# Optimization experiments

Hardware: AMD Instinct MI355X
Metric: run time of the kernel (lower is better)

Reference implementation:

```python
"""Hybrid post-norm (DeepNorm) decoder layer with parallel head groups.

Each layer runs three sub-layers. Each one reads the current residual stream, which the
previous LayerNorm has already normalised, and updates it as x <- LN(alpha*x + f(x)).
  1. Hybrid token mixer. One combined input projection D -> [pool | lru_x | lru_gate] feeds
     two parallel head groups, each half of the mixing width:
       A: multi-scale causal pooling, 4 channel groups with trailing windows 2/4/8/16
          (cumulative-sum form), mean minus token, per-group linear map, per-channel scale.
       B: Griffin recurrent branch. Width-4 causal depthwise conv, then RG-LRU
          (block-diagonal gates, associative scan), multiplied by a GeLU gate branch.
     The head-group outputs are concatenated and passed through one output projection.
  2. 4-head cross-attention from every position into 256 fixed memory tokens.
  3. Squared-ReLU MLP (hidden 4*D).
Inputs:  x (BATCH, SEQ, D_MODEL), mem (BATCH, 256, D_MODEL), per-layer params stacked on a DEPTH axis.
Output:  (BATCH, SEQ, D_MODEL).
"""
import jax, jax.numpy as jnp
from jax import lax

D_MODEL = 2048
BATCH = 4
SEQ = 4096
DEPTH = 1

MIX_WIDTH = D_MODEL
POOL_WIDTH = MIX_WIDTH // 2
LRU_WIDTH = MIX_WIDTH - POOL_WIDTH
POOL_WINDOWS = (2, 4, 8, 16)
N_POOL_GROUPS = len(POOL_WINDOWS)
POOL_GROUP = POOL_WIDTH // N_POOL_GROUPS
LRU_HEADS = 8
LRU_HEAD_DIM = LRU_WIDTH // LRU_HEADS
CONV_WIDTH = 4
LRU_C = 8.0
N_MEM = 256
XATTN_HEADS = 4
XATTN_HEAD_DIM = D_MODEL // XATTN_HEADS
D_FF = 4 * D_MODEL
LN_EPS = 1e-5
DEEPNORM_ALPHA = (2.0 * DEPTH) ** 0.25
DEEPNORM_BETA = (8.0 * DEPTH) ** -0.25


def layer_norm(x, g, b):
    xf = x.astype(jnp.float32)
    mu = jnp.mean(xf, axis=-1, keepdims=True)
    var = jnp.mean(jnp.square(xf - mu), axis=-1, keepdims=True)
    y = (xf - mu) * lax.rsqrt(var + LN_EPS)
    return (y * g.astype(jnp.float32) + b.astype(jnp.float32)).astype(x.dtype)


def multiscale_pool(u, w_pool, b_pool, pool_scale):
    B, S, _ = u.shape
    uf = u.astype(jnp.float32).reshape(B, S, N_POOL_GROUPS, POOL_GROUP)
    csum = jnp.cumsum(uf, axis=1)
    t = jnp.arange(S)
    means = []
    for g, w in enumerate(POOL_WINDOWS):
        c = csum[:, :, g]
        c_prev = jnp.pad(c, ((0, 0), (w, 0), (0, 0)))[:, :S]
        cnt = jnp.minimum(t + 1, w).astype(jnp.float32)[None, :, None]
        means.append((c - c_prev) / cnt)
    mixed = (jnp.stack(means, axis=2) - uf).astype(u.dtype)
    y = jnp.einsum('bsgc,gcd->bsgd', mixed, w_pool) + b_pool
    return y.reshape(B, S, POOL_WIDTH) * pool_scale


def causal_depthwise_conv(x, w, b):
    S = x.shape[1]
    xp = jnp.pad(x, ((0, 0), (CONV_WIDTH - 1, 0), (0, 0)))
    y = xp[:, 0:S] * w[0]
    for k in range(1, CONV_WIDTH):
        y = y + xp[:, k:k + S] * w[k]
    return y + b


def rg_lru(x, w_a, b_a, w_x, b_x, lam):
    B, S, _ = x.shape
    xh = x.reshape(B, S, LRU_HEADS, LRU_HEAD_DIM)
    r = jax.nn.sigmoid(jnp.einsum('bshi,hij->bshj', xh, w_a) + b_a).reshape(B, S, LRU_WIDTH)
    i = jax.nn.sigmoid(jnp.einsum('bshi,hij->bshj', xh, w_x) + b_x).reshape(B, S, LRU_WIDTH)
    log_a = -LRU_C * r.astype(jnp.float32) * jax.nn.softplus(-lam.astype(jnp.float32))
    a = jnp.exp(log_a)
    mult = jnp.sqrt(-jnp.expm1(2.0 * log_a))
    mult = jnp.where((jnp.arange(S) == 0)[None, :, None], 1.0, mult)
    bterm = mult * (i * x).astype(jnp.float32)

    def combine(lhs, rhs):
        a1, b1 = lhs
        a2, b2 = rhs
        return a1 * a2, a2 * b1 + b2

    _, h = lax.associative_scan(combine, (a, bterm), axis=1)
    return h.astype(x.dtype)


def hybrid_mixer(x, w_in, conv_w, conv_b, w_a, b_a, w_x, b_x, lam,
                 w_pool, b_pool, pool_scale, w_out):
    proj = x @ w_in
    u_pool = proj[..., :POOL_WIDTH]
    u_lru = proj[..., POOL_WIDTH:POOL_WIDTH + LRU_WIDTH]
    u_gate = proj[..., POOL_WIDTH + LRU_WIDTH:]
    y_pool = multiscale_pool(u_pool, w_pool, b_pool, pool_scale)
    h = rg_lru(causal_depthwise_conv(u_lru, conv_w, conv_b), w_a, b_a, w_x, b_x, lam)
    y_lru = h * jax.nn.gelu(u_gate)
    return jnp.concatenate([y_pool, y_lru], axis=-1) @ w_out


def memory_cross_attention(x, mem, w_q, w_k, w_v, w_o):
    B, S, _ = x.shape
    M = mem.shape[1]
    q = (x @ w_q).reshape(B, S, XATTN_HEADS, XATTN_HEAD_DIM)
    k = (mem @ w_k).reshape(B, M, XATTN_HEADS, XATTN_HEAD_DIM)
    v = (mem @ w_v).reshape(B, M, XATTN_HEADS, XATTN_HEAD_DIM)
    s = jnp.einsum('bqhd,bmhd->bhqm', q, k).astype(jnp.float32) * (XATTN_HEAD_DIM ** -0.5)
    p = jax.nn.softmax(s, axis=-1).astype(v.dtype)
    o = jnp.einsum('bhqm,bmhd->bqhd', p, v).reshape(B, S, D_MODEL)
    return o @ w_o


def squared_relu_mlp(x, w1, w2):
    return jnp.square(jax.nn.relu(x @ w1)) @ w2


def setup_inputs(seed: int = 0) -> dict:
    key = jax.random.key(seed)
    ks = jax.random.split(key, 32)
    f32 = jnp.float32

    def nrm(k, shape, scale):
        return jax.random.normal(k, shape, f32) * scale

    L = DEPTH
    u = jax.random.uniform(ks[10], (L, LRU_WIDTH), f32, 0.9, 0.999)
    s = u ** (1.0 / LRU_C)
    lam = jnp.log(s) - jnp.log1p(-s)
    return {
        "x": nrm(ks[0], (BATCH, SEQ, D_MODEL), 1.0),
        "mem": nrm(ks[1], (BATCH, N_MEM, D_MODEL), 1.0),
        "w_in": nrm(ks[2], (L, D_MODEL, POOL_WIDTH + 2 * LRU_WIDTH), D_MODEL ** -0.5),
        "conv_w": nrm(ks[3], (L, CONV_WIDTH, LRU_WIDTH), CONV_WIDTH ** -0.5),
        "conv_b": nrm(ks[4], (L, LRU_WIDTH), 0.01),
        "w_a": nrm(ks[5], (L, LRU_HEADS, LRU_HEAD_DIM, LRU_HEAD_DIM), LRU_HEAD_DIM ** -0.5),
        "b_a": nrm(ks[6], (L, LRU_HEADS, LRU_HEAD_DIM), 0.01),
        "w_x": nrm(ks[7], (L, LRU_HEADS, LRU_HEAD_DIM, LRU_HEAD_DIM), LRU_HEAD_DIM ** -0.5),
        "b_x": nrm(ks[8], (L, LRU_HEADS, LRU_HEAD_DIM), 0.01),
        "lru_lambda": lam,
        "w_pool": nrm(ks[11], (L, N_POOL_GROUPS, POOL_GROUP, POOL_GROUP), POOL_GROUP ** -0.5),
        "b_pool": nrm(ks[12], (L, N_POOL_GROUPS, POOL_GROUP), 0.01),
        "pool_scale": 1.0 + nrm(ks[13], (L, POOL_WIDTH), 0.1),
        "w_out": nrm(ks[14], (L, MIX_WIDTH, D_MODEL), MIX_WIDTH ** -0.5 * DEEPNORM_BETA),
        "ln1_g": 1.0 + nrm(ks[15], (L, D_MODEL), 0.05),
        "ln1_b": nrm(ks[16], (L, D_MODEL), 0.01),
        "w_q": nrm(ks[17], (L, D_MODEL, D_MODEL), D_MODEL ** -0.5),
        "w_k": nrm(ks[18], (L, D_MODEL, D_MODEL), D_MODEL ** -0.5),
        "w_v": nrm(ks[19], (L, D_MODEL, D_MODEL), D_MODEL ** -0.5 * DEEPNORM_BETA),
        "w_o": nrm(ks[20], (L, D_MODEL, D_MODEL), D_MODEL ** -0.5 * DEEPNORM_BETA),
        "ln2_g": 1.0 + nrm(ks[21], (L, D_MODEL), 0.05),
        "ln2_b": nrm(ks[22], (L, D_MODEL), 0.01),
        "w_ff1": nrm(ks[23], (L, D_MODEL, D_FF), D_MODEL ** -0.5 * DEEPNORM_BETA),
        "w_ff2": nrm(ks[24], (L, D_FF, D_MODEL), D_FF ** -0.5 * DEEPNORM_BETA),
        "ln3_g": 1.0 + nrm(ks[25], (L, D_MODEL), 0.05),
        "ln3_b": nrm(ks[26], (L, D_MODEL), 0.01),
    }


def reference(x, mem, w_in, conv_w, conv_b, w_a, b_a, w_x, b_x, lru_lambda,
              w_pool, b_pool, pool_scale, w_out, ln1_g, ln1_b,
              w_q, w_k, w_v, w_o, ln2_g, ln2_b, w_ff1, w_ff2, ln3_g, ln3_b):
    for l in range(DEPTH):
        y = hybrid_mixer(x, w_in[l], conv_w[l], conv_b[l], w_a[l], b_a[l], w_x[l], b_x[l],
                         lru_lambda[l], w_pool[l], b_pool[l], pool_scale[l], w_out[l])
        x = layer_norm(DEEPNORM_ALPHA * x + y, ln1_g[l], ln1_b[l])
        y = memory_cross_attention(x, mem, w_q[l], w_k[l], w_v[l], w_o[l])
        x = layer_norm(DEEPNORM_ALPHA * x + y, ln2_g[l], ln2_b[l])
        y = squared_relu_mlp(x, w_ff1[l], w_ff2[l])
        x = layer_norm(DEEPNORM_ALPHA * x + y, ln3_g[l], ln3_b[l])
    return x
```

## Files before the change

kernel.hip:

```cpp
#include <hip/hip_runtime.h>
#include <hip/hip_cooperative_groups.h>
#include <cstdio>
#include <cstdint>
namespace cg = cooperative_groups;

#ifndef PROBE_DUP_MASK
#define PROBE_DUP_MASK 0
#endif
#ifndef PROBE_LN
#define PROBE_LN 0
#endif
#ifndef PROBE_PREFIX
#define PROBE_PREFIX -1
#endif
#ifndef MK_N_LAUNCHES
#define MK_N_LAUNCHES 1
#endif

#define LAS __attribute__((address_space(3)))
typedef unsigned short bf16_t;
typedef short bf16x8 __attribute__((ext_vector_type(8)));
typedef float f32x4 __attribute__((ext_vector_type(4)));
typedef float f32x2 __attribute__((ext_vector_type(2)));
typedef unsigned u32x4 __attribute__((ext_vector_type(4)));
typedef unsigned u32x2 __attribute__((ext_vector_type(2)));
typedef _Float16 f16x2 __attribute__((ext_vector_type(2)));

constexpr int T = 16384, SEQ = 4096, D = 2048, NPROJ = 3072, DFF = 8192, NMEMROWS = 1024;
constexpr float LN_EPS = 1e-5f;
constexpr float ALPHA = 1.189207115002721f;

constexpr size_t MiB = 1u << 20;
constexpr size_t WS_CTL = 0, CTL_BYTES = 1 * MiB;
constexpr size_t CTL_C1 = 64 * 1024, CTL_C2 = 96 * 1024, CTL_STATS2 = 128 * 1024, CTL_ZERO = 256 * 1024;
constexpr size_t WS_WFF1 = 2 * MiB, WS_WFF2 = 34 * MiB, WS_WIN = 66 * MiB, WS_WOUT = 78 * MiB, WS_WQ = 86 * MiB, WS_WK = 94 * MiB, WS_WV = 102 * MiB, WS_WO = 110 * MiB;
constexpr size_t WS_Y3 = 66 * MiB;
constexpr size_t WS_WPOOL = 118 * MiB, WS_WAX = 118 * MiB + 512 * 1024;
constexpr size_t WS_MEMB = 119 * MiB, WS_KB = 123 * MiB, WS_VT = 127 * MiB;
constexpr size_t WS_XB = 131 * MiB;
constexpr size_t WS_BF = 131 * MiB;
constexpr size_t WS_PROJ = 195 * MiB;
constexpr size_t WS_Q = 195 * MiB;
constexpr size_t WS_PB = 259 * MiB;
constexpr size_t WS_A2 = 291 * MiB;
constexpr size_t WS_SUM = 291 * MiB;
constexpr size_t WS_O = 291 * MiB;
constexpr size_t WS_MIX = 355 * MiB;
constexpr size_t WS_AF = 419 * MiB;
constexpr size_t WS_H = 195 * MiB;
constexpr size_t WS_END = 483 * MiB;

constexpr int LDS_BYTES = 147456;
constexpr int LDS_X = 131072;
constexpr int LDS_BARST = 131072 + 8192;

__device__ __forceinline__ unsigned cvt_pk_bf16(float lo, float hi) { unsigned r; asm volatile("v_cvt_pk_bf16_f32 %0, %1, %2" : "=v"(r) : "v"(lo), "v"(hi)); return r; }
__device__ __forceinline__ float bf_lo(unsigned w) { return __uint_as_float(w << 16); }
__device__ __forceinline__ float bf_hi(unsigned w) { return __uint_as_float(w & 0xffff0000u); }
__device__ __forceinline__ float bf2f(bf16_t b) { return __uint_as_float(((unsigned)b) << 16); }
__device__ __forceinline__ bf16_t f2bf(float f) { unsigned u = __float_as_uint(f); return (bf16_t)((u + 0x7fffu + ((u >> 16) & 1u)) >> 16); }
__device__ __forceinline__ float wave_sum(float v) {
#pragma unroll
    for (int o = 1; o < 64; o <<= 1) v += __shfl_xor(v, o);
    return v;
}
__device__ __forceinline__ unsigned pk_f16(float lo, float hi) { f16x2 v; v.x = (_Float16)lo; v.y = (_Float16)hi; return __builtin_bit_cast(unsigned, v); }
__device__ __forceinline__ float h_lo(unsigned w) { return (float)__builtin_bit_cast(f16x2, w).x; }
__device__ __forceinline__ float h_hi(unsigned w) { return (float)__builtin_bit_cast(f16x2, w).y; }
__device__ __forceinline__ float sigmoidf_(float x) { return 1.0f / (1.0f + __expf(-x)); }
__device__ __forceinline__ float gelu_tanh(float x) {
    const float z = 0.7978845608028654f * (x + 0.044715f * x * x * x);
    const float e = __expf(2.0f * z);
    const float th = 1.0f - 2.0f / (e + 1.0f);
    return 0.5f * x * (1.0f + th);
}

namespace pg8 {
constexpr int BM = 256, BK = 64, HALF = 128, HTB = HALF * BK * 2, STAGE_BYTES = 8 * HTB, NXCD = 8, WGM = 8;
__host__ __device__ __forceinline__ int lds_byte(int r, int c) { const int st = (r >> 4) * 2 + (c >> 5), rr = r & 15, cc = c & 31, ob = rr * 64 + cc * 2; return st * 1024 + (ob ^ (((ob >> 9) & 1) << 5)); }
// ... 10 lines not shown
        A = A_; Bt = Bt_; lda = lda_; ldb = ldb_; nMg = nMg_; nVM = nG * nMg_; nN = nN_; nwg = nVM * nN_; G = G_; c = c_;
        ga1 = ga0 = gb1 = gb0 = 0; gdiv = 1; wgm = WGM;
    }
    __device__ __forceinline__ bool next(int i, Unit& u) const {
        const long L = (long)i * G + c; if (L >= nwg) return false;
        int wgid = (int)L; { const int q = nwg / NXCD, r = nwg % NXCD, xcd = wgid % NXCD, off = wgid / NXCD; wgid = (xcd < r ? xcd * (q + 1) : r * (q + 1) + (xcd - r) * q) + off; }
        const int nig = wgm * nN, gid = wgid / nig, fm = gid * wgm, gsz = (nVM - fm) < wgm ? (nVM - fm) : wgm;
        const int vm = fm + ((wgid % nig) % gsz); u.pn = (wgid % nig) / gsz; u.g = vm / nMg; u.pm = vm % nMg; return true;
    }
    __device__ __forceinline__ const char* a_ptr(const Unit& u) const { return (const char*)(A + (long)(u.g / gdiv) * ga1 + (long)(u.g % gdiv) * ga0 + (long)u.pm * BM * lda); }
    __device__ __forceinline__ const char* b_ptr(const Unit& u) const { return (const char*)(Bt + (long)(u.g / gdiv) * gb1 + (long)(u.g % gdiv) * gb0 + (long)u.pn * BM * ldb); }
};

struct EpiBf16 {
    static constexpr bool PERM = true;
    bf16_t* O; int ldc; long go1, go0; int gdiv; int act;
    __device__ __forceinline__ void operator()(f32x4 (&acc)[2][2][4][2], const Unit& u, int wr, int wc, int fr, int fq, LAS unsigned char*) const {
        bf16_t* base = O + (long)(u.g / gdiv) * go1 + (long)(u.g % gdiv) * go0 + ((size_t)u.pm * BM + wr * 64 + fr) * ldc + u.pn * BM + wc * 32 + 8 * fq;
#pragma unroll
        for (int ai = 0; ai < 2; ++ai)
#pragma unroll
            for (int m = 0; m < 4; ++m) { bf16_t* rowp = base + (size_t)(ai * HALF + m * 16) * ldc;
#pragma unroll
                for (int bj = 0; bj < 2; ++bj) { f32x4 v0 = acc[ai][bj][m][0], v1 = acc[ai][bj][m][1];
                    if (act == 1) {
#pragma unroll
                        for (int j = 0; j < 4; ++j) { const float a0 = fmaxf(v0[j], 0.f), a1 = fmaxf(v1[j], 0.f); v0[j] = a0 * a0; v1[j] = a1 * a1; } }
                    u32x4 w; w.x = cvt_pk_bf16(v0[0], v0[1]); w.y = cvt_pk_bf16(v0[2], v0[3]); w.z = cvt_pk_bf16(v1[0], v1[1]); w.w = cvt_pk_bf16(v1[2], v1[3]);
                    *(u32x4*)(rowp + bj * HALF) = w; } }
    }
};
struct EpiResStat {
    static constexpr bool PERM = true;
    bf16_t* X; float* stats;
    __device__ __forceinline__ void operator()(f32x4 (&acc)[2][2][4][2], const Unit& u, int wr, int wc, int fr, int fq, LAS unsigned char*) const {
        bf16_t* base = X + ((size_t)u.pm * BM + wr * 64 + fr) * D + u.pn * BM + wc * 32 + 8 * fq;
        u32x4 xr[2][4][2];
#pragma unroll
        for (int ai = 0; ai < 2; ++ai)
#pragma unroll
            for (int m = 0; m < 4; ++m)
#pragma unroll
                for (int bj = 0; bj < 2; ++bj) xr[ai][m][bj] = *(const u32x4*)(base + (size_t)(ai * HALF + m * 16) * D + bj * HALF);
#pragma unroll
        for (int ai = 0; ai < 2; ++ai)
#pragma unroll
            for (int m = 0; m < 4; ++m) { float s = 0.f, q = 0.f;
#pragma unroll
                for (int bj = 0; bj < 2; ++bj) { const u32x4 x = xr[ai][m][bj]; const f32x4 a0 = acc[ai][bj][m][0], a1 = acc[ai][bj][m][1];
                    u32x4 w; w.x = cvt_pk_bf16(bf_lo(x.x) * ALPHA + a0[0], bf_hi(x.x) * ALPHA + a0[1]); w.y = cvt_pk_bf16(bf_lo(x.y) * ALPHA + a0[2], bf_hi(x.y) * ALPHA + a0[3]);
                    w.z = cvt_pk_bf16(bf_lo(x.z) * ALPHA + a1[0], bf_hi(x.z) * ALPHA + a1[1]); w.w = cvt_pk_bf16(bf_lo(x.w) * ALPHA + a1[2], bf_hi(x.w) * ALPHA + a1[3]);
                    const float z[8] = {bf_lo(w.x), bf_hi(w.x), bf_lo(w.y), bf_hi(w.y), bf_lo(w.z), bf_hi(w.z), bf_lo(w.w), bf_hi(w.w)};
#pragma unroll
                    for (int e = 0; e < 8; ++e) { s += z[e]; q += z[e] * z[e]; }
                    *(u32x4*)(base + (size_t)(ai * HALF + m * 16) * D + bj * HALF) = w; }
                s += __shfl_xor(s, 16); s += __shfl_xor(s, 32); q += __shfl_xor(q, 16); q += __shfl_xor(q, 32);
                if (fq == 0) { float* st = stats + 2 * ((size_t)u.pm * BM + ai * HALF + wr * 64 + m * 16 + fr);
                    __hip_atomic_fetch_add(st, s, __ATOMIC_RELAXED, __HIP_MEMORY_SCOPE_AGENT); __hip_atomic_fetch_add(st + 1, q, __ATOMIC_RELAXED, __HIP_MEMORY_SCOPE_AGENT); } }
    }
};
struct EpiFF1 {
    static constexpr bool PERM = true;
    bf16_t* O; const float* stats; const float* c1; const float* c2; int row0;
    __device__ __forceinline__ void operator()(f32x4 (&acc)[2][2][4][2], const Unit& u, int wr, int wc, int fr, int fq, LAS unsigned char*) const {
        const int col0 = u.pn * BM + wc * 32 + 8 * fq;
        bf16_t* base = O + ((size_t)u.pm * BM + wr * 64 + fr) * DFF + col0;
        f32x4 c1v[2][2], c2v[2][2];
#pragma unroll
        for (int bj = 0; bj < 2; ++bj)
#pragma unroll
            for (int n = 0; n < 2; ++n) { c1v[bj][n] = *(const f32x4*)(c1 + col0 + bj * HALF + 4 * n); c2v[bj][n] = *(const f32x4*)(c2 + col0 + bj * HALF + 4 * n); }
        f32x2 st[2][4];
#pragma unroll
        for (int ai = 0; ai < 2; ++ai)
#pragma unroll
            for (int m = 0; m < 4; ++m) st[ai][m] = *(const f32x2*)(stats + 2 * ((size_t)row0 + (size_t)u.pm * BM + ai * HALF + wr * 64 + m * 16 + fr));
#pragma unroll
        for (int ai = 0; ai < 2; ++ai)
#pragma unroll
            for (int m = 0; m < 4; ++m) { bf16_t* rowp = base + (size_t)(ai * HALF + m * 16) * DFF;
                const float mean = st[ai][m].x * (1.0f / D); const float var = fmaxf(st[ai][m].y * (1.0f / D) - mean * mean, 0.f); const float rstd = 1.0f / sqrtf(var + LN_EPS);
#pragma unroll
                for (int bj = 0; bj < 2; ++bj) { f32x4 v0 = (acc[ai][bj][m][0] - c1v[bj][0] * mean) * rstd + c2v[bj][0], v1 = (acc[ai][bj][m][1] - c1v[bj][1] * mean) * rstd + c2v[bj][1];
#pragma unroll
                    for (int j = 0; j < 4; ++j) { const float a0 = fmaxf(v0[j], 0.f), a1 = fmaxf(v1[j], 0.f); v0[j] = a0 * a0; v1[j] = a1 * a1; }
                    u32x4 w; w.x = cvt_pk_bf16(v0[0], v0[1]); w.y = cvt_pk_bf16(v0[2], v0[3]); w.z = cvt_pk_bf16(v1[0], v1[1]); w.w = cvt_pk_bf16(v1[2], v1[3]);
                    *(u32x4*)(rowp + bj * HALF) = w; } }
    }
};
struct EpiPool {
// ... 53 lines not shown
                bw.x = pk_f16(bv[0][0], bv[0][1]); bw.y = pk_f16(bv[0][2], bv[0][3]); bw.z = pk_f16(bv[1][0], bv[1][1]); bw.w = pk_f16(bv[1][2], bv[1][3]);
                *(u32x4*)(AH + (size_t)row * 1024 + ch0) = dw; *(u32x4*)(BH + (size_t)row * 1024 + ch0) = bw; }
    }
};
struct EpiSoftmax {
    static constexpr bool PERM = true;
    bf16_t* P; float scale_log2e;
    __device__ __forceinline__ void operator()(f32x4 (&acc)[2][2][4][2], const Unit& u, int wr, int wc, int fr, int fq, LAS unsigned char* lds) const {
        LAS f32x2* X = (LAS f32x2*)(lds + LDS_X);
        float mxs[2][4];
#pragma unroll
        for (int ai = 0; ai < 2; ++ai)
#pragma unroll
            for (int m = 0; m < 4; ++m) {
                float mx = -3.0e38f;
#pragma unroll
                for (int bj = 0; bj < 2; ++bj)
#pragma unroll
                    for (int n = 0; n < 2; ++n) { acc[ai][bj][m][n] = acc[ai][bj][m][n] * scale_log2e; const f32x4 x = acc[ai][bj][m][n]; mx = fmaxf(mx, fmaxf(fmaxf(x[0], x[1]), fmaxf(x[2], x[3]))); }
                mx = fmaxf(mx, __shfl_xor(mx, 16)); mx = fmaxf(mx, __shfl_xor(mx, 32));
                float s = 0.f;
#pragma unroll
                for (int bj = 0; bj < 2; ++bj)
#pragma unroll
                    for (int n = 0; n < 2; ++n) { f32x4 x = acc[ai][bj][m][n];
#pragma unroll
                        for (int j = 0; j < 4; ++j) { x[j] = __builtin_amdgcn_exp2f(x[j] - mx); s += x[j]; }
                        acc[ai][bj][m][n] = x; }
                s += __shfl_xor(s, 16); s += __shfl_xor(s, 32);
                mxs[ai][m] = mx;
                if (fq == 0) X[(ai * HALF + wr * 64 + m * 16 + fr) * 4 + wc] = (f32x2){mx, s};
            }
        asm volatile("s_waitcnt lgkmcnt(0)" ::: "memory"); __builtin_amdgcn_s_barrier(); asm volatile("" ::: "memory");
        bf16_t* base = P + ((size_t)u.g * SEQ + (size_t)u.pm * BM + wr * 64 + fr) * 256 + wc * 32 + 8 * fq;
#pragma unroll
        for (int ai = 0; ai < 2; ++ai)
#pragma unroll
            for (int m = 0; m < 4; ++m) { const int r = ai * HALF + wr * 64 + m * 16 + fr;
                const f32x2 p0 = X[r * 4 + 0], p1 = X[r * 4 + 1], p2 = X[r * 4 + 2], p3 = X[r * 4 + 3];
                const float M = fmaxf(fmaxf(p0.x, p1.x), fmaxf(p2.x, p3.x));
                const float tot = p0.y * __builtin_amdgcn_exp2f(p0.x - M) + p1.y * __builtin_amdgcn_exp2f(p1.x - M) + p2.y * __builtin_amdgcn_exp2f(p2.x - M) + p3.y * __builtin_amdgcn_exp2f(p3.x - M);
                const float f = __builtin_amdgcn_exp2f(mxs[ai][m] - M) / tot;
                bf16_t* rowp = base + (size_t)(ai * HALF + m * 16) * 256;
#pragma unroll
                for (int bj = 0; bj < 2; ++bj) { const f32x4 v0 = acc[ai][bj][m][0] * f, v1 = acc[ai][bj][m][1] * f;
                    u32x4 w; w.x = cvt_pk_bf16(v0[0], v0[1]); w.y = cvt_pk_bf16(v0[2], v0[3]); w.z = cvt_pk_bf16(v1[0], v1[1]); w.w = cvt_pk_bf16(v1[2], v1[3]);
                    *(u32x4*)(rowp + bj * HALF) = w; } }
    }
};

template <class Epi, class Sched, bool ALIGN_EPI, bool SP2>
__device__ __forceinline__ void gemm_phase(LAS unsigned char* lds, const int K_, const Sched& S, const Epi& E) {
    int K = K_; asm volatile("" : "+s"(K));
    int tid_ = threadIdx.x; asm volatile("" : "+v"(tid_));
    const int tid = tid_, wid = __builtin_amdgcn_readfirstlane(tid >> 6), lane = tid & 63, wr = wid >> 2, wc = wid & 3, fr = lane & 15, fq = lane >> 4;
    const int nt = K / BK;
    unsigned voffA[2], voffB[2];
#pragma unroll
    for (int i = 0; i < 2; ++i) { int R, C; stage_rc(tid * 16 + i * 8192, R, C); const int Rb = Epi::PERM ? ((R & ~31) + perm32(R & 31)) : R;
        voffA[i] = (unsigned)(R * S.lda + C) * 2u; voffB[i] = (unsigned)(Rb * S.ldb + C) * 2u; }
    const size_t kstep = (size_t)(BK * 2);
    const size_t hstepA = (size_t)HALF * S.lda * 2, hstepB = (size_t)HALF * S.ldb * 2;
    const unsigned ldsw = (unsigned)wid * 1024u;
    const int aoff = lds_byte(wr * 64 + fr, fq * 8), boff = lds_byte(wc * 32 + fr, fq * 8);
#define PG8_SA(b, h) (((b) * 2 + (h)) * HTB)
#define PG8_SB(b, h) ((4 + (b) * 2 + (h)) * HTB)
#define PG8_STAGE(bufoff, gbase, voff) do { _Pragma("unroll") for (int _i = 0; _i < 2; ++_i) \
        __builtin_amdgcn_global_load_lds((const unsigned*)((const char*)(gbase) + (voff)[_i]), (LAS unsigned*)(lds + (bufoff) + ldsw + _i * 8192), 16, 0, 0); } while (0)
#define PG8_LDA(dst, b, h) do { _Pragma("unroll") for (int m = 0; m < 4; ++m) _Pragma("unroll") for (int k = 0; k < 2; ++k) dst[m][k] = *(const LAS bf16x8*)(lds + PG8_SA(b, h) + aoff + m * 2048 + k * 1024); } while (0)
#define PG8_LDB(dst, b, h) do { _Pragma("unroll") for (int n = 0; n < 2; ++n) _Pragma("unroll") for (int k = 0; k < 2; ++k) dst[n][k] = *(const LAS bf16x8*)(lds + PG8_SB(b, h) + boff + n * 2048 + k * 1024); } while (0)
#define PG8_MMA(ai, bj, At, Bt) do { __builtin_amdgcn_s_setprio(1); _Pragma("unroll") for (int m = 0; m < 4; ++m) _Pragma("unroll") for (int n = 0; n < 2; ++n) _Pragma("unroll") for (int k = 0; k < 2; ++k) \
        acc[ai][bj][m][n] = __builtin_amdgcn_mfma_f32_16x16x32_bf16(Bt[n][k], At[m][k], acc[ai][bj][m][n], 0, 0, 0); __builtin_amdgcn_s_setprio(0); } while (0)
#define PG8_WAIT_V(n) asm volatile("s_waitcnt vmcnt(" #n ")" ::: "memory")
#define PG8_WAIT_L(n) asm volatile("s_waitcnt lgkmcnt(" #n ")" ::: "memory")
#define PG8_BAR __builtin_amdgcn_s_barrier()
#define PG8_SCHED __builtin_amdgcn_sched_barrier(0)
// ... 222 lines not shown
            const unsigned tg = og / nx;
            if (og + 1u == (tg + 1u) * nx) xb_add(&bar[XB_TOPGEN], 1u);
            else XB_SPIN(xb_ld(&bar[XB_TOPGEN]) == tg, bar);
            __builtin_amdgcn_fence(__ATOMIC_ACQUIRE, "agent");
            xb_add(&bar[XB_XGEN(b.x)], 1u);
            asm volatile("s_waitcnt vmcnt(0)" ::: "memory");
        } else {
            XB_SPIN(xb_ld(&bar[XB_XGEN(b.x)]) == gen, bar);
            __builtin_amdgcn_fence(__ATOMIC_ACQUIRE, "agent");
            asm volatile("s_waitcnt vmcnt(0)" ::: "memory");
        }
    }
    __syncthreads();
}

struct Args { const float* in[26]; float* out; unsigned char* ws; int ph_lo, ph_hi; };
constexpr int N_PHASES = 15;

__global__ void __launch_bounds__(512, 2) fwd_mega(Args args) {
    extern __shared__ __attribute__((aligned(16))) unsigned char lds_raw[];
    LAS unsigned char* lds = (LAS unsigned char*)lds_raw;
    const int G = gridDim.x, bid = blockIdx.x;
    const int NGW = G * 8; const long NGT = (long)G * 512;
#define PHASE_IDS() int tid = threadIdx.x; asm volatile("" : "+v"(tid)); const int lane = tid & 63, wave = __builtin_amdgcn_readfirstlane(tid >> 6); \
    const int gw = bid * 8 + wave; const long gt = (long)bid * 512 + tid; (void)lane; (void)gw; (void)gt;
    unsigned char* ws = args.ws;
    const float* x = args.in[0]; const float* mem = args.in[1];
    bf16_t* WIN = (bf16_t*)(ws + WS_WIN); bf16_t* WOUT = (bf16_t*)(ws + WS_WOUT); bf16_t* WQ = (bf16_t*)(ws + WS_WQ); bf16_t* WK = (bf16_t*)(ws + WS_WK);
    bf16_t* WV = (bf16_t*)(ws + WS_WV); bf16_t* WO = (bf16_t*)(ws + WS_WO); bf16_t* WFF1 = (bf16_t*)(ws + WS_WFF1); bf16_t* WFF2 = (bf16_t*)(ws + WS_WFF2);
    bf16_t* WPOOL = (bf16_t*)(ws + WS_WPOOL); bf16_t* WAX = (bf16_t*)(ws + WS_WAX);
    bf16_t* MEMB = (bf16_t*)(ws + WS_MEMB); bf16_t* KB = (bf16_t*)(ws + WS_KB); bf16_t* VT = (bf16_t*)(ws + WS_VT);
    bf16_t* XB = (bf16_t*)(ws + WS_XB); unsigned short* BH = (unsigned short*)(ws + WS_BF); bf16_t* PROJ = (bf16_t*)(ws + WS_PROJ); bf16_t* Y3 = (bf16_t*)(ws + WS_Y3); bf16_t* QB = (bf16_t*)(ws + WS_Q); bf16_t* YB = (bf16_t*)(ws + WS_Q);
    bf16_t* PB = (bf16_t*)(ws + WS_PB); bf16_t* A2 = (bf16_t*)(ws + WS_A2); float* SUMP = (float*)(ws + WS_SUM); float* SUMH = SUMP + 4 * 64 * 1024;
    bf16_t* OB = (bf16_t*)(ws + WS_O); bf16_t* MIX = (bf16_t*)(ws + WS_MIX); unsigned short* AH = (unsigned short*)(ws + WS_AF); bf16_t* HB = (bf16_t*)(ws + WS_H);
    float* out = args.out;
    float* C1 = (float*)(ws + WS_CTL + CTL_C1); float* C2 = (float*)(ws + WS_CTL + CTL_C2); float* STATS2 = (float*)(ws + WS_CTL + CTL_STATS2);
    const int lo = args.ph_lo, hi = args.ph_hi;
#define IN(k) (lo <= (k) && (k) < hi)
#define SEAM(k) do { if (IN(k) && IN((k) + 1)) { xcd_barrier(bar); } } while (0)
    volatile LAS unsigned* bst = (volatile LAS unsigned*)(lds + LDS_BARST);
    if (threadIdx.x < 4) bst[threadIdx.x] = 0u;
    __syncthreads();
    XcdBarrier bar = xcd_barrier_post((unsigned*)(ws + WS_CTL) + 4096, bst);
    if (lo < -1) cg::this_grid().sync();

    if (IN(0)) for (int rep_ = 0; rep_ <= ((PROBE_DUP_MASK >> 0) & 1); ++rep_) {
        PHASE_IDS();
        LAS float* scr = (LAS float*)(lds + wave * 16640);
        constexpr int I_IN = 32 * 48, I_SQ = 32 * 32, I_F1 = 32 * 128, I_F2 = 128 * 32, I_POOL = 4 * 16, I_AX = 16 * 4;
        constexpr int NIT = I_IN + 5 * I_SQ + I_F1 + I_F2 + I_POOL + I_AX;
#define P0_RESOLVE(it_, d_) do { int r = (it_); \
            if (r < I_F1) { d_ = TDesc{args.in[22], WFF1, D, DFF, 0, r, 1}; break; } r -= I_F1; \
            if (r < I_F2) { d_ = TDesc{args.in[23], WFF2, DFF, D, 0, r, 0}; break; } r -= I_F2; \
            if (r < I_IN) { d_ = TDesc{args.in[2], WIN, D, NPROJ, 0, r, 0}; break; } r -= I_IN; \
            if (r < I_SQ) { d_ = TDesc{args.in[13], WOUT, D, D, 0, r, 0}; break; } r -= I_SQ; \
            if (r < I_SQ) { d_ = TDesc{args.in[16], WQ, D, D, 0, r, 0}; break; } r -= I_SQ; \
            if (r < I_SQ) { d_ = TDesc{args.in[17], WK, D, D, 0, r, 0}; break; } r -= I_SQ; \
            if (r < I_SQ) { d_ = TDesc{args.in[18], WV, D, D, 0, r, 0}; break; } r -= I_SQ; \
            if (r < I_SQ) { d_ = TDesc{args.in[19], WO, D, D, 0, r, 0}; break; } r -= I_SQ; \
            if (r < I_POOL) { const int g = r >> 4; d_ = TDesc{args.in[10] + (size_t)g * 65536, WPOOL + (size_t)g * 65536, 256, 256, 0, r & 15, 0}; break; } r -= I_POOL; \
            { const int mtx = r >> 2, h = mtx >> 1, which = mtx & 1;       \
              d_ = TDesc{args.in[which ? 7 : 5] + (size_t)h * 16384, WAX + (size_t)h * 32768, 128, 128, which * 128, r & 3, 0}; } } while (0)
        if (gw < NIT) {
            TDesc dc, dn; f32x4 vc[16], vn[16];
            P0_RESOLVE(gw, dc); p0_item_load(dc, vc, lane);
            for (int it = gw;;) {
                const int itn = it + NGW; const bool has_next = itn < NIT;
                if (has_next) { P0_RESOLVE(itn, dn); p0_item_load(dn, vn, lane); }
                p0_item_store(dc, vc, scr, lane, args.in[20], args.in[21], C1, C2);
                if (!has_next) break;
                dc = dn; it = itn;
#pragma unroll
                for (int i = 0; i < 16; ++i) vc[i] = vn[i];
            }
        }
#undef P0_RESOLVE
#pragma unroll 4
        for (long i = gt; i < (long)T * D / 8; i += NGT) { const f32x4 a = __builtin_nontemporal_load((const f32x4*)(x + i * 8)), b = __builtin_nontemporal_load((const f32x4*)(x + i * 8 + 4));
            u32x4 w; w.x = cvt_pk_bf16(a[0], a[1]); w.y = cvt_pk_bf16(a[2], a[3]); w.z = cvt_pk_bf16(b[0], b[1]); w.w = cvt_pk_bf16(b[2], b[3]); *(u32x4*)(XB + i * 8) = w; }
        for (long i = gt; i < (long)NMEMROWS * D / 8; i += NGT) { const f32x4 a = *(const f32x4*)(mem + i * 8), b = *(const f32x4*)(mem + i * 8 + 4);
            u32x4 w; w.x = cvt_pk_bf16(a[0], a[1]); w.y = cvt_pk_bf16(a[2], a[3]); w.z = cvt_pk_bf16(b[0], b[1]); w.w = cvt_pk_bf16(b[2], b[3]); *(u32x4*)(MEMB + i * 8) = w; }
        __syncthreads();
    }
    SEAM(0);

    if (IN(1)) for (int rep_ = 0; rep_ <= ((PROBE_DUP_MASK >> 1) & 1); ++rep_) {
        { pg8::GSched S; S.init(XB, D, WIN, D, 1, 64, 12, G, bid); pg8::EpiBf16 E{PROJ, NPROJ, 0, 0, 1, 0};
          pg8::gemm_phase<pg8::EpiBf16, pg8::GSched, true, PG8_SP2>(lds, D, S, E); }
    }
    SEAM(1);

    if (IN(2)) for (int rep_ = 0; rep_ <= ((PROBE_DUP_MASK >> 2) & 1); ++rep_) {
        PHASE_IDS();
        const float* conv_w = args.in[3]; const float* conv_b = args.in[4];
        for (long it = gt; it < (long)(T / 32) * 256; it += NGT) {
            const int chunk = (int)(it & 255), r0 = (int)(it >> 8) * 32, pos0 = r0 & (SEQ - 1);
            if (chunk < 128) {
                const int g = chunk >> 5, w = 2 << g;
                const bf16_t* p = PROJ + (size_t)r0 * NPROJ + chunk * 8;
                float s[8];
#pragma unroll
                for (int j = 0; j < 8; ++j) s[j] = 0.f;
                for (int k = 1; k < w; ++k) { if (pos0 - k >= 0) { const u32x4 v = *(const u32x4*)(p - (size_t)k * NPROJ);
                    s[0] += bf_lo(v.x); s[1] += bf_hi(v.x); s[2] += bf_lo(v.y); s[3] += bf_hi(v.y); s[4] += bf_lo(v.z); s[5] += bf_hi(v.z); s[6] += bf_lo(v.w); s[7] += bf_hi(v.w); } }
#pragma unroll 8
                for (int t = 0; t < 32; ++t) {
                    const int pos = pos0 + t;
                    const u32x4 v = *(const u32x4*)(p + (size_t)t * NPROJ);
                    const float u[8] = {bf_lo(v.x), bf_hi(v.x), bf_lo(v.y), bf_hi(v.y), bf_lo(v.z), bf_hi(v.z), bf_lo(v.w), bf_hi(v.w)};
#pragma unroll
                    for (int j = 0; j < 8; ++j) s[j] += u[j];
                    const int cnt = (pos + 1) < w ? (pos + 1) : w; const float inv = 1.0f / (float)cnt;
// ... 6 lines not shown
            } else {
                const int c = (chunk - 128) * 8;
                const bf16_t* p = PROJ + (size_t)r0 * NPROJ + 1024 + c;
                float cw[4][8], cb[8];
#pragma unroll
                for (int k = 0; k < 4; ++k) { const f32x4 w0 = *(const f32x4*)(conv_w + k * 1024 + c), w1 = *(const f32x4*)(conv_w + k * 1024 + c + 4);
                    cw[k][0] = w0[0]; cw[k][1] = w0[1]; cw[k][2] = w0[2]; cw[k][3] = w0[3]; cw[k][4] = w1[0]; cw[k][5] = w1[1]; cw[k][6] = w1[2]; cw[k][7] = w1[3]; }
                { const f32x4 b0 = *(const f32x4*)(conv_b + c), b1 = *(const f32x4*)(conv_b + c + 4); cb[0] = b0[0]; cb[1] = b0[1]; cb[2] = b0[2]; cb[3] = b0[3]; cb[4] = b1[0]; cb[5] = b1[1]; cb[6] = b1[2]; cb[7] = b1[3]; }
                const u32x4 zero = {0u, 0u, 0u, 0u};
                u32x4 v0 = zero, v1 = zero, v2 = zero;
                if (pos0 > 0) { v0 = *(const u32x4*)(p - 3 * (size_t)NPROJ); v1 = *(const u32x4*)(p - 2 * (size_t)NPROJ); v2 = *(const u32x4*)(p - (size_t)NPROJ); }
#pragma unroll 8
                for (int t = 0; t < 32; ++t) {
                    const u32x4 v3 = *(const u32x4*)(p + (size_t)t * NPROJ);
                    float s[8];
#pragma unroll
                    for (int j = 0; j < 8; ++j) s[j] = cb[j];
#define CONV_TAP(k, v) s[0] += cw[k][0] * bf_lo(v.x); s[1] += cw[k][1] * bf_hi(v.x); s[2] += cw[k][2] * bf_lo(v.y); s[3] += cw[k][3] * bf_hi(v.y); \
                       s[4] += cw[k][4] * bf_lo(v.z); s[5] += cw[k][5] * bf_hi(v.z); s[6] += cw[k][6] * bf_lo(v.w); s[7] += cw[k][7] * bf_hi(v.w);
                    CONV_TAP(0, v0) CONV_TAP(1, v1) CONV_TAP(2, v2) CONV_TAP(3, v3)
#undef CONV_TAP
                    u32x4 o; o.x = cvt_pk_bf16(s[0], s[1]); o.y = cvt_pk_bf16(s[2], s[3]); o.z = cvt_pk_bf16(s[4], s[5]); o.w = cvt_pk_bf16(s[6], s[7]);
                    *(u32x4*)(A2 + (size_t)(r0 + t) * D + 1024 + c) = o;
                    v0 = v1; v1 = v2; v2 = v3;
                }
            }
        }
    }
    SEAM(2);

    if (IN(3)) for (int rep_ = 0; rep_ <= ((PROBE_DUP_MASK >> 3) & 1); ++rep_) {
        if (bid < 32) { pg8::GSched S; S.init(MEMB, D, WK, D, 1, 4, 8, 32, bid); pg8::EpiBf16 E{KB, D, 0, 0, 1, 0};
          pg8::gemm_phase<pg8::EpiBf16, pg8::GSched, true, PG8_SP2>(lds, D, S, E); }
        else if (bid < 64) { pg8::GSched S; S.init(WV, D, MEMB, D, 1, 8, 4, 32, bid - 32); pg8::EpiBf16 E{VT, NMEMROWS, 0, 0, 1, 0};
          pg8::gemm_phase<pg8::EpiBf16, pg8::GSched, true, PG8_SP2>(lds, D, S, E); }
        else {
        const int G2 = G - 64, c2 = bid - 64;
        { pg8::GSched S; S.init(A2, D, WPOOL, 256, 4, 64, 1, G2, c2); S.ga1 = 256; S.gb1 = 65536; pg8::EpiPool E{MIX, args.in[11], args.in[12]};
          pg8::gemm_phase<pg8::EpiPool, pg8::GSched, true, PG8_SP2>(lds, 256, S, E); }
        { pg8::GSched S; S.init(A2 + 1024, D, WAX, 128, 8, 64, 1, G2, (c2 + 128) % G2); S.ga1 = 128; S.gb1 = 32768; pg8::EpiLru E{A2, args.in[6], args.in[8], args.in[9], AH, BH};
          pg8::gemm_phase<pg8::EpiLru, pg8::GSched, true, PG8_SP2>(lds, 128, S, E); }
        }
    }
    SEAM(3);

    if (IN(4)) for (int rep_ = 0; rep_ <= ((PROBE_DUP_MASK >> 4) & 1); ++rep_) {
        PHASE_IDS();
        for (int it = (int)gt; it < 4 * 64 * 512; it += (int)NGT) {
            const int c2 = it & 511, k = (it >> 9) & 63, b = it >> 15;
            const size_t o0 = ((size_t)b * SEQ + k * 64) * 1024 + 2 * c2;
            const unsigned short* pa = AH + o0; const unsigned short* pb = BH + o0;
            float h0 = 0.f, h1 = 0.f, P0 = 1.f, P1 = 1.f;
#pragma unroll 8
            for (int t = 0; t < 64; ++t) { const unsigned dw = *(const unsigned*)(pa + (size_t)t * 1024), bw = *(const unsigned*)(pb + (size_t)t * 1024);
                const float a0 = 1.0f - h_lo(dw), a1 = 1.0f - h_hi(dw); h0 = a0 * h0 + h_lo(bw); h1 = a1 * h1 + h_hi(bw); P0 *= a0; P1 *= a1; }
            *(f32x2*)(SUMP + (size_t)(b * 64 + k) * 1024 + 2 * c2) = (f32x2){P0, P1}; *(f32x2*)(SUMH + (size_t)(b * 64 + k) * 1024 + 2 * c2) = (f32x2){h0, h1};
        }
    }
    SEAM(4);

    if (IN(5)) for (int rep_ = 0; rep_ <= ((PROBE_DUP_MASK >> 5) & 1); ++rep_) {
        PHASE_IDS();
        for (int it = (int)gt; it < 4 * 64 * 512; it += (int)NGT) {
            const int c2 = it & 511, k = (it >> 9) & 63, b = it >> 15;
            const float* sp = SUMP + (size_t)b * 65536 + 2 * c2; const float* sh = SUMH + (size_t)b * 65536 + 2 * c2;
            float h0 = 0.f, h1 = 0.f;
#pragma unroll 8
            for (int kk = 0; kk < k; ++kk) { const f32x2 p = *(const f32x2*)(sp + kk * 1024), q = *(const f32x2*)(sh + kk * 1024); h0 = h0 * p.x + q.x; h1 = h1 * p.y + q.y; }
            const size_t r0 = (size_t)b * SEQ + k * 64;
            const unsigned short* pa = AH + r0 * 1024 + 2 * c2; const unsigned short* pb = BH + r0 * 1024 + 2 * c2;
            const bf16_t* pg = PROJ + r0 * NPROJ + 2048 + 2 * c2; bf16_t* po = MIX + r0 * D + 1024 + 2 * c2;
#pragma unroll 8
            for (int t = 0; t < 64; ++t) { const unsigned dw = *(const unsigned*)(pa + (size_t)t * 1024), bw = *(const unsigned*)(pb + (size_t)t * 1024), gw2 = *(const unsigned*)(pg + (size_t)t * NPROJ);
                h0 = (1.0f - h_lo(dw)) * h0 + h_lo(bw); h1 = (1.0f - h_hi(dw)) * h1 + h_hi(bw);
                *(unsigned*)(po + (size_t)t * D) = cvt_pk_bf16(h0 * gelu_tanh(bf_lo(gw2)), h1 * gelu_tanh(bf_hi(gw2))); }
        }
    }
    SEAM(5);

    if (IN(6)) for (int rep_ = 0; rep_ <= ((PROBE_DUP_MASK >> 6) & 1); ++rep_) {
        pg8::GSched S; S.init(MIX, D, WOUT, D, 1, 64, 8, G, bid); pg8::EpiBf16 E{YB, D, 0, 0, 1, 0};
        pg8::gemm_phase<pg8::EpiBf16, pg8::GSched, true, PG8_SP2>(lds, D, S, E);
    }
    SEAM(6);
    if (IN(7)) for (int rep_ = 0; rep_ <= ((PROBE_DUP_MASK >> 7) & 1); ++rep_) { PHASE_IDS(); ln_rows<false>(x, YB, nullptr, args.in[14], args.in[15], XB, gw, NGW, lane); }
    SEAM(7);
    if (IN(8)) for (int rep_ = 0; rep_ <= ((PROBE_DUP_MASK >> 8) & 1); ++rep_) {
        pg8::GSched S; S.init(XB, D, WQ, D, 1, 64, 8, G, bid); pg8::EpiBf16 E{QB, D, 0, 0, 1, 0};
        pg8::gemm_phase<pg8::EpiBf16, pg8::GSched, true, PG8_SP2>(lds, D, S, E);
    }
    SEAM(8);
    if (IN(9)) for (int rep_ = 0; rep_ <= ((PROBE_DUP_MASK >> 9) & 1); ++rep_) {
        pg8::GSched S; S.init(QB, D, KB, D, 16, 16, 1, G, bid); S.gdiv = 4; S.ga1 = (long)SEQ * D; S.ga0 = 512; S.gb1 = 256L * D; S.gb0 = 512;
        pg8::EpiSoftmax E{PB, 0.04419417382415922f * 1.4426950408889634f};
        pg8::gemm_phase<pg8::EpiSoftmax, pg8::GSched, true, PG8_SP2>(lds, 512, S, E);
    }
    SEAM(9);
    if (IN(10)) for (int rep_ = 0; rep_ <= ((PROBE_DUP_MASK >> 10) & 1); ++rep_) {
        pg8::GSched S; S.init(PB, 256, VT, NMEMROWS, 16, 16, 2, G, bid); S.gdiv = 4; S.ga1 = 4L * SEQ * 256; S.ga0 = (long)SEQ * 256; S.gb1 = 256; S.gb0 = 512L * NMEMROWS;
        pg8::EpiBf16 E{OB, D, (long)SEQ * D, 512, 4, 0};
        pg8::gemm_phase<pg8::EpiBf16, pg8::GSched, true, PG8_SP2>(lds, 256, S, E);
    }
    SEAM(10);
    if (IN(11)) {
        pg8::GSched S; S.init(OB, D, WO, D, 1, 64, 8, G, bid); pg8::EpiResStat E{XB, STATS2};
        pg8::gemm_phase<pg8::EpiResStat, pg8::GSched, true, PG8_SP2>(lds, D, S, E);
    }
    SEAM(11);
    constexpr size_t CH_ROWS = T / 2;
    if (IN(13)) {
        { pg8::GSched S; S.init(XB, D, WFF1, D, 1, 32, 32, G, bid); S.wgm = 4; pg8::EpiFF1 E{HB, STATS2, C1, C2, 0};
          pg8::gemm_phase<pg8::EpiFF1, pg8::GSched, true, PG8_SP2>(lds, D, S, E); }
        xcd_barrier(bar);
        { pg8::GSched S; S.init(HB, DFF, WFF2, DFF, 1, 32, 8, G, bid); S.wgm = 4; pg8::EpiBf16 E{Y3, D, 0, 0, 1, 0};
          pg8::gemm_phase<pg8::EpiBf16, pg8::GSched, true, PG8_SP2>(lds, DFF, S, E); }
        { pg8::GSched S; S.init(XB + CH_ROWS * D, D, WFF1, D, 1, 32, 32, G, bid); S.wgm = 4; pg8::EpiFF1 E{HB + CH_ROWS * DFF, STATS2, C1, C2, (int)CH_ROWS};
          pg8::gemm_phase<pg8::EpiFF1, pg8::GSched, true, PG8_SP2>(lds, D, S, E); }
    }
    SEAM(13);
    if (IN(14)) {
        pg8::GSched S; S.init(HB + CH_ROWS * DFF, DFF, WFF2, DFF, 1, 32, 8, G, bid); S.wgm = 4; pg8::EpiBf16 E{Y3 + CH_ROWS * D, D, 0, 0, 1, 0};
        pg8::gemm_phase<pg8::EpiBf16, pg8::GSched, true, PG8_SP2>(lds, DFF, S, E);
    }
    SEAM(14);
    if (IN(15)) for (int rep_ = 0; rep_ <= ((PROBE_DUP_MASK >> 15) & 1); ++rep_) { PHASE_IDS(); ln_rows_folded(XB, STATS2, args.in[20], args.in[21], Y3, out, args.in[24], args.in[25], gw, NGW, lane); }
#undef IN
#undef SEAM
}

extern "C" void kernel_launch(void* const* d_in, const int* in_sizes, int n_in, void* d_out, int out_size, void* d_ws, size_t ws_size, hipStream_t stream) {
    static int grid = 0;
    if (grid == 0) {
        if (n_in != 26 || out_size != T * D || ws_size < WS_END) { fprintf(stderr, "kernel_launch: unexpected shapes (n_in %d out %d ws %zu)\n", n_in, out_size, ws_size); grid = -1; return; }
        int dev = 0, cus = 0, per_cu = 0;
        (void)hipGetDevice(&dev);
        (void)hipDeviceGetAttribute(&cus, hipDeviceAttributeMultiprocessorCount, dev);
        if (hipFuncSetAttribute((const void*)fwd_mega, hipFuncAttributeMaxDynamicSharedMemorySize, LDS_BYTES) != hipSuccess) { fprintf(stderr, "kernel_launch: hipFuncSetAttribute failed\n"); grid = -1; return; }
        if (hipOccupancyMaxActiveBlocksPerMultiprocessor(&per_cu, (const void*)fwd_mega, 512, LDS_BYTES) != hipSuccess || per_cu < 1) { fprintf(stderr, "kernel_launch: occupancy query says %d\n", per_cu); grid = -1; return; }
        grid = cus;
// ... 22 lines not shown
```

Measured before the change: 1.787 ms.

## Fold Q and output projections into memory-side K and V products

Cross-attention is reassociated. Wq is pre-multiplied into the memory keys per head (MT = K_h·Wq_h^T), so scores come straight from the normalised activations without a separate Q GEMM. Likewise V·Wo is precomputed per head (NT), so the softmax probabilities, now stored with all heads concatenated, multiply NT directly, removing the PV GEMM and the output-projection GEMM over the sequence. This trades the sequence-length GEMMs for small memory-side products and a score GEMM with K=2048 instead of 512. It also changes bf16 rounding points and converts Wq in the prologue instead of through the transpose path.

```diff
diff --git a/kernel.hip b/kernel.hip
--- a/kernel.hip
+++ b/kernel.hip
@@ -45,6 +45,8 @@
 constexpr size_t WS_A2 = 291 * MiB;
 constexpr size_t WS_SUM = 291 * MiB;
 constexpr size_t WS_O = 291 * MiB;
+constexpr size_t WS_MT = 295 * MiB;
+constexpr size_t WS_NT = 311 * MiB;
 constexpr size_t WS_MIX = 355 * MiB;
 constexpr size_t WS_AF = 419 * MiB;
 constexpr size_t WS_H = 195 * MiB;
@@ -121,9 +123,10 @@
 };
 struct EpiResStat {
     static constexpr bool PERM = true;
-    bf16_t* X; float* stats;
+    bf16_t* X; float* stats; int rpg;
     __device__ __forceinline__ void operator()(f32x4 (&acc)[2][2][4][2], const Unit& u, int wr, int wc, int fr, int fq, LAS unsigned char*) const {
-        bf16_t* base = X + ((size_t)u.pm * BM + wr * 64 + fr) * D + u.pn * BM + wc * 32 + 8 * fq;
+        const int pmg = u.g * rpg + u.pm;
+        bf16_t* base = X + ((size_t)pmg * BM + wr * 64 + fr) * D + u.pn * BM + wc * 32 + 8 * fq;
         u32x4 xr[2][4][2];
 #pragma unroll
         for (int ai = 0; ai < 2; ++ai)
@@ -144,7 +147,7 @@
                     for (int e = 0; e < 8; ++e) { s += z[e]; q += z[e] * z[e]; }
                     *(u32x4*)(base + (size_t)(ai * HALF + m * 16) * D + bj * HALF) = w; }
                 s += __shfl_xor(s, 16); s += __shfl_xor(s, 32); q += __shfl_xor(q, 16); q += __shfl_xor(q, 32);
-                if (fq == 0) { float* st = stats + 2 * ((size_t)u.pm * BM + ai * HALF + wr * 64 + m * 16 + fr);
+                if (fq == 0) { float* st = stats + 2 * ((size_t)pmg * BM + ai * HALF + wr * 64 + m * 16 + fr);
                     __hip_atomic_fetch_add(st, s, __ATOMIC_RELAXED, __HIP_MEMORY_SCOPE_AGENT); __hip_atomic_fetch_add(st + 1, q, __ATOMIC_RELAXED, __HIP_MEMORY_SCOPE_AGENT); } }
     }
 };
@@ -264,7 +267,7 @@
                 if (fq == 0) X[(ai * HALF + wr * 64 + m * 16 + fr) * 4 + wc] = (f32x2){mx, s};
             }
         asm volatile("s_waitcnt lgkmcnt(0)" ::: "memory"); __builtin_amdgcn_s_barrier(); asm volatile("" ::: "memory");
-        bf16_t* base = P + ((size_t)u.g * SEQ + (size_t)u.pm * BM + wr * 64 + fr) * 256 + wc * 32 + 8 * fq;
+        bf16_t* base = P + ((size_t)(u.g >> 2) * SEQ + (size_t)u.pm * BM + wr * 64 + fr) * 1024 + (u.g & 3) * 256 + wc * 32 + 8 * fq;
 #pragma unroll
         for (int ai = 0; ai < 2; ++ai)
 #pragma unroll
@@ -273,7 +276,7 @@
                 const float M = fmaxf(fmaxf(p0.x, p1.x), fmaxf(p2.x, p3.x));
                 const float tot = p0.y * __builtin_amdgcn_exp2f(p0.x - M) + p1.y * __builtin_amdgcn_exp2f(p1.x - M) + p2.y * __builtin_amdgcn_exp2f(p2.x - M) + p3.y * __builtin_amdgcn_exp2f(p3.x - M);
                 const float f = __builtin_amdgcn_exp2f(mxs[ai][m] - M) / tot;
-                bf16_t* rowp = base + (size_t)(ai * HALF + m * 16) * 256;
+                bf16_t* rowp = base + (size_t)(ai * HALF + m * 16) * 1024;
 #pragma unroll
                 for (int bj = 0; bj < 2; ++bj) { const f32x4 v0 = acc[ai][bj][m][0] * f, v1 = acc[ai][bj][m][1] * f;
                     u32x4 w; w.x = cvt_pk_bf16(v0[0], v0[1]); w.y = cvt_pk_bf16(v0[2], v0[3]); w.z = cvt_pk_bf16(v1[0], v1[1]); w.w = cvt_pk_bf16(v1[2], v1[3]);
@@ -562,7 +565,7 @@
     bf16_t* MEMB = (bf16_t*)(ws + WS_MEMB); bf16_t* KB = (bf16_t*)(ws + WS_KB); bf16_t* VT = (bf16_t*)(ws + WS_VT);
     bf16_t* XB = (bf16_t*)(ws + WS_XB); unsigned short* BH = (unsigned short*)(ws + WS_BF); bf16_t* PROJ = (bf16_t*)(ws + WS_PROJ); bf16_t* Y3 = (bf16_t*)(ws + WS_Y3); bf16_t* QB = (bf16_t*)(ws + WS_Q); bf16_t* YB = (bf16_t*)(ws + WS_Q);
     bf16_t* PB = (bf16_t*)(ws + WS_PB); bf16_t* A2 = (bf16_t*)(ws + WS_A2); float* SUMP = (float*)(ws + WS_SUM); float* SUMH = SUMP + 4 * 64 * 1024;
-    bf16_t* OB = (bf16_t*)(ws + WS_O); bf16_t* MIX = (bf16_t*)(ws + WS_MIX); unsigned short* AH = (unsigned short*)(ws + WS_AF); bf16_t* HB = (bf16_t*)(ws + WS_H);
+    bf16_t* OB = (bf16_t*)(ws + WS_O); bf16_t* MIX = (bf16_t*)(ws + WS_MIX); bf16_t* MT = (bf16_t*)(ws + WS_MT); bf16_t* NT = (bf16_t*)(ws + WS_NT); unsigned short* AH = (unsigned short*)(ws + WS_AF); bf16_t* HB = (bf16_t*)(ws + WS_H);
     float* out = args.out;
     float* C1 = (float*)(ws + WS_CTL + CTL_C1); float* C2 = (float*)(ws + WS_CTL + CTL_C2); float* STATS2 = (float*)(ws + WS_CTL + CTL_STATS2);
     const int lo = args.ph_lo, hi = args.ph_hi;
@@ -578,13 +581,12 @@
         PHASE_IDS();
         LAS float* scr = (LAS float*)(lds + wave * 16640);
         constexpr int I_IN = 32 * 48, I_SQ = 32 * 32, I_F1 = 32 * 128, I_F2 = 128 * 32, I_POOL = 4 * 16, I_AX = 16 * 4;
-        constexpr int NIT = I_IN + 5 * I_SQ + I_F1 + I_F2 + I_POOL + I_AX;
+        constexpr int NIT = I_IN + 4 * I_SQ + I_F1 + I_F2 + I_POOL + I_AX;
 #define P0_RESOLVE(it_, d_) do { int r = (it_); \
             if (r < I_F1) { d_ = TDesc{args.in[22], WFF1, D, DFF, 0, r, 1}; break; } r -= I_F1; \
             if (r < I_F2) { d_ = TDesc{args.in[23], WFF2, DFF, D, 0, r, 0}; break; } r -= I_F2; \
             if (r < I_IN) { d_ = TDesc{args.in[2], WIN, D, NPROJ, 0, r, 0}; break; } r -= I_IN; \
             if (r < I_SQ) { d_ = TDesc{args.in[13], WOUT, D, D, 0, r, 0}; break; } r -= I_SQ; \
-            if (r < I_SQ) { d_ = TDesc{args.in[16], WQ, D, D, 0, r, 0}; break; } r -= I_SQ; \
             if (r < I_SQ) { d_ = TDesc{args.in[17], WK, D, D, 0, r, 0}; break; } r -= I_SQ; \
             if (r < I_SQ) { d_ = TDesc{args.in[18], WV, D, D, 0, r, 0}; break; } r -= I_SQ; \
             if (r < I_SQ) { d_ = TDesc{args.in[19], WO, D, D, 0, r, 0}; break; } r -= I_SQ; \
@@ -608,6 +610,8 @@
 #pragma unroll 4
         for (long i = gt; i < (long)T * D / 8; i += NGT) { const f32x4 a = __builtin_nontemporal_load((const f32x4*)(x + i * 8)), b = __builtin_nontemporal_load((const f32x4*)(x + i * 8 + 4));
             u32x4 w; w.x = cvt_pk_bf16(a[0], a[1]); w.y = cvt_pk_bf16(a[2], a[3]); w.z = cvt_pk_bf16(b[0], b[1]); w.w = cvt_pk_bf16(b[2], b[3]); *(u32x4*)(XB + i * 8) = w; }
+        for (long i = gt; i < (long)D * D / 8; i += NGT) { const f32x4 a = __builtin_nontemporal_load((const f32x4*)(args.in[16] + i * 8)), b = __builtin_nontemporal_load((const f32x4*)(args.in[16] + i * 8 + 4));
+            u32x4 w; w.x = cvt_pk_bf16(a[0], a[1]); w.y = cvt_pk_bf16(a[2], a[3]); w.z = cvt_pk_bf16(b[0], b[1]); w.w = cvt_pk_bf16(b[2], b[3]); *(u32x4*)(WQ + i * 8) = w; }
         for (long i = gt; i < (long)NMEMROWS * D / 8; i += NGT) { const f32x4 a = *(const f32x4*)(mem + i * 8), b = *(const f32x4*)(mem + i * 8 + 4);
             u32x4 w; w.x = cvt_pk_bf16(a[0], a[1]); w.y = cvt_pk_bf16(a[2], a[3]); w.z = cvt_pk_bf16(b[0], b[1]); w.w = cvt_pk_bf16(b[2], b[3]); *(u32x4*)(MEMB + i * 8) = w; }
         __syncthreads();
@@ -680,7 +684,7 @@
     if (IN(3)) for (int rep_ = 0; rep_ <= ((PROBE_DUP_MASK >> 3) & 1); ++rep_) {
         if (bid < 32) { pg8::GSched S; S.init(MEMB, D, WK, D, 1, 4, 8, 32, bid); pg8::EpiBf16 E{KB, D, 0, 0, 1, 0};
           pg8::gemm_phase<pg8::EpiBf16, pg8::GSched, true, PG8_SP2>(lds, D, S, E); }
-        else if (bid < 64) { pg8::GSched S; S.init(WV, D, MEMB, D, 1, 8, 4, 32, bid - 32); pg8::EpiBf16 E{VT, NMEMROWS, 0, 0, 1, 0};
+        else if (bid < 64) { pg8::GSched S; S.init(MEMB, D, WV, D, 1, 4, 8, 32, bid - 32); pg8::EpiBf16 E{VT, D, 0, 0, 1, 0};
           pg8::gemm_phase<pg8::EpiBf16, pg8::GSched, true, PG8_SP2>(lds, D, S, E); }
         else {
         const int G2 = G - 64, c2 = bid - 64;
@@ -704,6 +708,13 @@
                 const float a0 = 1.0f - h_lo(dw), a1 = 1.0f - h_hi(dw); h0 = a0 * h0 + h_lo(bw); h1 = a1 * h1 + h_hi(bw); P0 *= a0; P1 *= a1; }
             *(f32x2*)(SUMP + (size_t)(b * 64 + k) * 1024 + 2 * c2) = (f32x2){P0, P1}; *(f32x2*)(SUMH + (size_t)(b * 64 + k) * 1024 + 2 * c2) = (f32x2){h0, h1};
         }
+        __syncthreads();
+        if (bid < 128) { pg8::GSched S; S.init(KB, D, WQ, D, 16, 1, 8, 128, bid); S.gdiv = 4; S.ga1 = 256L * D; S.ga0 = 512; S.gb1 = 0; S.gb0 = 512;
+          pg8::EpiBf16 E{MT, D, 4L * 256 * D, 256L * D, 4, 0};
+          pg8::gemm_phase<pg8::EpiBf16, pg8::GSched, true, PG8_SP2>(lds, 512, S, E); }
+        else { pg8::GSched S; S.init(WO, D, VT, D, 16, 8, 1, 128, bid - 128); S.gdiv = 4; S.ga1 = 0; S.ga0 = 512; S.gb1 = 256L * D; S.gb0 = 512;
+          pg8::EpiBf16 E{NT, 1024, 2048L * 1024, 256, 4, 0};
+          pg8::gemm_phase<pg8::EpiBf16, pg8::GSched, true, PG8_SP2>(lds, 512, S, E); }
     }
     SEAM(4);
 
@@ -733,26 +744,15 @@
     SEAM(6);
     if (IN(7)) for (int rep_ = 0; rep_ <= ((PROBE_DUP_MASK >> 7) & 1); ++rep_) { PHASE_IDS(); ln_rows<false>(x, YB, nullptr, args.in[14], args.in[15], XB, gw, NGW, lane); }
     SEAM(7);
-    if (IN(8)) for (int rep_ = 0; rep_ <= ((PROBE_DUP_MASK >> 8) & 1); ++rep_) {
-        pg8::GSched S; S.init(XB, D, WQ, D, 1, 64, 8, G, bid); pg8::EpiBf16 E{QB, D, 0, 0, 1, 0};
-        pg8::gemm_phase<pg8::EpiBf16, pg8::GSched, true, PG8_SP2>(lds, D, S, E);
-    }
-    SEAM(8);
-    if (IN(9)) for (int rep_ = 0; rep_ <= ((PROBE_DUP_MASK >> 9) & 1); ++rep_) {
-        pg8::GSched S; S.init(QB, D, KB, D, 16, 16, 1, G, bid); S.gdiv = 4; S.ga1 = (long)SEQ * D; S.ga0 = 512; S.gb1 = 256L * D; S.gb0 = 512;
+    if (IN(9)) {
+        pg8::GSched S; S.init(XB, D, MT, D, 16, 16, 1, G, bid); S.gdiv = 4; S.ga1 = (long)SEQ * D; S.ga0 = 0; S.gb1 = 4L * 256 * D; S.gb0 = 256L * D;
         pg8::EpiSoftmax E{PB, 0.04419417382415922f * 1.4426950408889634f};
-        pg8::gemm_phase<pg8::EpiSoftmax, pg8::GSched, true, PG8_SP2>(lds, 512, S, E);
+        pg8::gemm_phase<pg8::EpiSoftmax, pg8::GSched, true, PG8_SP2>(lds, D, S, E);
     }
     SEAM(9);
-    if (IN(10)) for (int rep_ = 0; rep_ <= ((PROBE_DUP_MASK >> 10) & 1); ++rep_) {
-        pg8::GSched S; S.init(PB, 256, VT, NMEMROWS, 16, 16, 2, G, bid); S.gdiv = 4; S.ga1 = 4L * SEQ * 256; S.ga0 = (long)SEQ * 256; S.gb1 = 256; S.gb0 = 512L * NMEMROWS;
-        pg8::EpiBf16 E{OB, D, (long)SEQ * D, 512, 4, 0};
-        pg8::gemm_phase<pg8::EpiBf16, pg8::GSched, true, PG8_SP2>(lds, 256, S, E);
-    }
-    SEAM(10);
     if (IN(11)) {
-        pg8::GSched S; S.init(OB, D, WO, D, 1, 64, 8, G, bid); pg8::EpiResStat E{XB, STATS2};
-        pg8::gemm_phase<pg8::EpiResStat, pg8::GSched, true, PG8_SP2>(lds, D, S, E);
+        pg8::GSched S; S.init(PB, 1024, NT, 1024, 4, 16, 8, G, bid); S.ga1 = (long)SEQ * 1024; S.gb1 = 2048L * 1024; pg8::EpiResStat E{XB, STATS2, 16};
+        pg8::gemm_phase<pg8::EpiResStat, pg8::GSched, true, PG8_SP2>(lds, 1024, S, E);
     }
     SEAM(11);
     constexpr size_t CH_ROWS = T / 2;
```

After: 1.646 ms. 1.09x faster.
